# Kernel optimization log

Hardware: AMD Instinct MI355X
Metric: run time of the kernel (lower is better)

## Reference

```python
"""Hybrid chunk-causal streaming-encoder trunk: DEPTH layers of one parallel-branch mixer sub-layer.

Each layer: h = RMSNorm(x); one combined input projection of h whose columns are split among
  A) stick-breaking attention (4 heads x 128, no positional encoding, strictly causal),
  B) multi-head latent attention (8 heads, low-rank q / kv latents, decoupled shared rotary key,
     per-head QK RMS-norm, block-causal chunk mask),
  C) RWKV-7 time mixing (8 heads x 64, data-dependent decay, vector-valued in-context state update),
  plus a SiLU gate path per branch and three D_MODEL-wide sigmoid merge gates.
Each branch output * SiLU(gate) is projected to D_MODEL, the three are merged by per-channel
sigmoid gates, then one output projection is added to the residual stream.

Input x: (BATCH, SEQ, D_MODEL) float32. Output: (BATCH, SEQ, D_MODEL).
"""
import jax, jax.numpy as jnp
from jax import lax

D_MODEL = 2048
BATCH = 2
SEQ = 4096
DEPTH = 2

CHUNK = 64
Q_BLOCK = 128
EPS = 1e-6

SB_HEADS = 4
SB_HEAD_DIM = 128
SB_WIDTH = SB_HEADS * SB_HEAD_DIM

MLA_HEADS = 8
MLA_NOPE = 128
MLA_ROPE = 64
MLA_QK = MLA_NOPE + MLA_ROPE
MLA_V = 128
MLA_WIDTH = MLA_HEADS * MLA_V
Q_LORA = 512
KV_LORA = 512
ROPE_THETA = 10000.0

RW_HEADS = 8
RW_HEAD_DIM = 64
RW_WIDTH = RW_HEADS * RW_HEAD_DIM
DECAY_LORA = 64
ICL_LORA = 64
RW_GN_EPS = 64e-5
RW_SHIFT_WIDTH = 3 * RW_WIDTH + DECAY_LORA + ICL_LORA

N_BRANCH = 3
SB_COLS = 4 * SB_WIDTH
MLA_COLS = Q_LORA + KV_LORA + MLA_ROPE + MLA_WIDTH
RW_COLS = RW_SHIFT_WIDTH + RW_WIDTH
GATE_COLS = N_BRANCH * D_MODEL
N_IN = SB_COLS + MLA_COLS + RW_COLS + GATE_COLS


def rms_norm(x, g, eps=EPS):
    xf = x.astype(jnp.float32)
    y = xf * lax.rsqrt(jnp.mean(xf * xf, axis=-1, keepdims=True) + eps)
    return (y * g.astype(jnp.float32)).astype(x.dtype)


def split_cols(t, sizes):
    out, start = [], 0
    for n in sizes:
        out.append(t[..., start:start + n])
        start += n
    return out


def rope(x, pos):
    half = x.shape[-1] // 2
    freqs = ROPE_THETA ** (-jnp.arange(half, dtype=jnp.float32) / half)
    ang = pos.astype(jnp.float32)[:, None] * freqs[None, :]
    cos = jnp.cos(ang)[None, :, None, :]
    sin = jnp.sin(ang)[None, :, None, :]
    x1, x2 = x[..., :half], x[..., half:]
    return jnp.concatenate([x1 * cos - x2 * sin, x1 * sin + x2 * cos], axis=-1).astype(x.dtype)


def stick_breaking_attention(q, k, v):
    S, Dh = q.shape[1], q.shape[-1]
    scale = Dh ** -0.5
    outs = []
    for i in range(S // Q_BLOCK):
        q0, q1 = i * Q_BLOCK, (i + 1) * Q_BLOCK
        z = jnp.einsum('bqhd,bkhd->bhqk', q[:, q0:q1], k[:, :q1]).astype(jnp.float32) * scale
        t_pos = q0 + jnp.arange(Q_BLOCK)
        s_pos = jnp.arange(q1)
        causal = s_pos[None, :] < t_pos[:, None]
        log_beta = jax.nn.log_sigmoid(z)
        log_fail = jnp.where(causal, log_beta - z, 0.0)
        between = lax.cumsum(log_fail, axis=3, reverse=True) - log_fail
        w = jnp.where(causal, jnp.exp(log_beta + between), 0.0)
        outs.append(jnp.einsum('bhqk,bkhd->bqhd', w.astype(v.dtype), v[:, :q1]))
    return jnp.concatenate(outs, axis=1)


def chunk_causal_softmax_attention(q, k, v):
    S, Dh = q.shape[1], q.shape[-1]
    scale = Dh ** -0.5
    outs = []
    for i in range(S // Q_BLOCK):
        q0, q1 = i * Q_BLOCK, (i + 1) * Q_BLOCK
        s = jnp.einsum('bqhd,bkhd->bhqk', q[:, q0:q1], k[:, :q1]).astype(jnp.float32) * scale
        t_chunk = (q0 + jnp.arange(Q_BLOCK)) // CHUNK
        s_chunk = jnp.arange(q1) // CHUNK
        mask = s_chunk[None, :] <= t_chunk[:, None]
        p = jax.nn.softmax(jnp.where(mask, s, -jnp.inf), axis=-1)
        outs.append(jnp.einsum('bhqk,bkhd->bqhd', p.astype(v.dtype), v[:, :q1]))
    return jnp.concatenate(outs, axis=1)


def rwkv7_scan(r, decay, k, v, a_vec, b_vec):
    B, S, H, N = r.shape

    def step(state, inp):
        r_t, w_t, k_t, v_t, a_t, b_t = inp
        sa = jnp.einsum('bhij,bhj->bhi', state, a_t)
        state = (state * w_t[:, :, None, :] + sa[..., None] * b_t[:, :, None, :]
                 + v_t[..., None] * k_t[:, :, None, :])
        return state, jnp.einsum('bhij,bhj->bhi', state, r_t)

    xs = tuple(jnp.moveaxis(t, 1, 0) for t in (r, decay, k, v, a_vec, b_vec))
    state0 = jnp.zeros((B, H, N, N), jnp.float32)
    _, out = lax.scan(step, state0, xs)
    return jnp.moveaxis(out, 0, 1)


def rwkv7_mixer(r, k, v, w_down, a_down, w0, w_up, a0, a_up, k_k, k_a, r_k, gn_g, gn_b):
    B, S, _ = r.shape
    dt = r.dtype
    f32 = jnp.float32
    heads = lambda t: t.astype(f32).reshape(B, S, RW_HEADS, RW_HEAD_DIM)
    w_log = -jax.nn.softplus(-(w0 + jnp.tanh(w_down) @ w_up).astype(f32)) - 0.5
    decay = jnp.exp(-jnp.exp(w_log))
    a = jax.nn.sigmoid((a0 + a_down @ a_up).astype(f32))
    kk = heads(k * k_k)
    kk = kk / jnp.maximum(jnp.sqrt(jnp.sum(kk * kk, axis=-1, keepdims=True)), 1e-12)
    k_mod = k.astype(f32) * (1.0 + (a - 1.0) * k_a.astype(f32))
    rh, kh, vh, ah = heads(r), heads(k_mod), heads(v), heads(a)
    o = rwkv7_scan(rh, heads(decay), kh, vh, -kk, kk * ah)
    mu = jnp.mean(o, axis=-1, keepdims=True)
    var = jnp.mean(jnp.square(o - mu), axis=-1, keepdims=True)
    o = ((o - mu) * lax.rsqrt(var + RW_GN_EPS)).reshape(B, S, RW_WIDTH)
    o = o * gn_g.astype(f32) + gn_b.astype(f32)
    bonus = jnp.sum(rh * kh * r_k.astype(f32), axis=-1, keepdims=True) * vh
    return (o + bonus.reshape(B, S, RW_WIDTH)).astype(dt)


def setup_inputs(seed: int = 0) -> dict:
    key = jax.random.key(seed)
    ks = iter(jax.random.split(key, 32))
    L = DEPTH
    nrm = lambda shape, scale: jax.random.normal(next(ks), shape, jnp.float32) * scale
    gain = lambda shape: 1.0 + 0.1 * jax.random.normal(next(ks), shape, jnp.float32)
    return {
        "x": nrm((BATCH, SEQ, D_MODEL), 1.0),
        "norm_g": gain((L, D_MODEL)),
        "w_in": nrm((L, D_MODEL, N_IN), D_MODEL ** -0.5),
        "mla_q_norm_g": gain((L, Q_LORA)),
        "mla_kv_norm_g": gain((L, KV_LORA)),
        "mla_w_uq": nrm((L, Q_LORA, MLA_HEADS * MLA_QK), Q_LORA ** -0.5),
        "mla_w_ukv": nrm((L, KV_LORA, MLA_HEADS * (MLA_NOPE + MLA_V)), KV_LORA ** -0.5),
        "mla_qn_g": gain((L, MLA_QK)),
        "mla_kn_g": gain((L, MLA_QK)),
        "rw_mu": jax.random.uniform(next(ks), (L, RW_SHIFT_WIDTH), jnp.float32),
        "rw_w0": jax.random.uniform(next(ks), (L, RW_WIDTH), jnp.float32, minval=-6.0, maxval=-1.0),
        "rw_w_up": nrm((L, DECAY_LORA, RW_WIDTH), 0.5 * DECAY_LORA ** -0.5),
        "rw_a0": nrm((L, RW_WIDTH), 0.5),
        "rw_a_up": nrm((L, ICL_LORA, RW_WIDTH), ICL_LORA ** -0.5),
        "rw_k_k": 0.85 + 0.05 * jax.random.normal(next(ks), (L, RW_WIDTH), jnp.float32),
        "rw_k_a": 1.0 + 0.05 * jax.random.normal(next(ks), (L, RW_WIDTH), jnp.float32),
        "rw_r_k": nrm((L, RW_HEADS, RW_HEAD_DIM), 0.1),
        "rw_gn_g": gain((L, RW_WIDTH)),
        "rw_gn_b": nrm((L, RW_WIDTH), 0.02),
        "w_br_sb": nrm((L, SB_WIDTH, D_MODEL), SB_WIDTH ** -0.5),
        "w_br_mla": nrm((L, MLA_WIDTH, D_MODEL), MLA_WIDTH ** -0.5),
        "w_br_rw": nrm((L, RW_WIDTH, D_MODEL), RW_WIDTH ** -0.5),
        "w_out": nrm((L, D_MODEL, D_MODEL), D_MODEL ** -0.5),
    }


def reference(x, norm_g, w_in, mla_q_norm_g, mla_kv_norm_g, mla_w_uq, mla_w_ukv, mla_qn_g, mla_kn_g,
              rw_mu, rw_w0, rw_w_up, rw_a0, rw_a_up, rw_k_k, rw_k_a, rw_r_k, rw_gn_g, rw_gn_b,
              w_br_sb, w_br_mla, w_br_rw, w_out):
    B, S, _ = x.shape
    pos = jnp.arange(S)
    for l in range(DEPTH):
        h = rms_norm(x, norm_g[l])
        p = h @ w_in[l]
        p_sb, p_mla, p_rw, p_gate = split_cols(p, (SB_COLS, MLA_COLS, RW_COLS, GATE_COLS))

        sq, sk, sv, sg = split_cols(p_sb, (SB_WIDTH,) * 4)
        sbh = lambda t: t.reshape(B, S, SB_HEADS, SB_HEAD_DIM)
        y_sb = stick_breaking_attention(sbh(sq), sbh(sk), sbh(sv)).reshape(B, S, SB_WIDTH)
        y_sb = y_sb * jax.nn.silu(sg)

        c_q, c_kv, k_rope, mg = split_cols(p_mla, (Q_LORA, KV_LORA, MLA_ROPE, MLA_WIDTH))
        q = (rms_norm(c_q, mla_q_norm_g[l]) @ mla_w_uq[l]).reshape(B, S, MLA_HEADS, MLA_QK)
        kv = (rms_norm(c_kv, mla_kv_norm_g[l]) @ mla_w_ukv[l]).reshape(B, S, MLA_HEADS, MLA_NOPE + MLA_V)
        k_nope, v_m = kv[..., :MLA_NOPE], kv[..., MLA_NOPE:]
        k = jnp.concatenate(
            [k_nope, jnp.broadcast_to(k_rope[:, :, None, :], (B, S, MLA_HEADS, MLA_ROPE))], axis=-1)
        q = rms_norm(q, mla_qn_g[l])
        k = rms_norm(k, mla_kn_g[l])
        q = jnp.concatenate([q[..., :MLA_NOPE], rope(q[..., MLA_NOPE:], pos)], axis=-1)
        k = jnp.concatenate([k[..., :MLA_NOPE], rope(k[..., MLA_NOPE:], pos)], axis=-1)
        y_mla = chunk_causal_softmax_attention(q, k, v_m).reshape(B, S, MLA_WIDTH)
        y_mla = y_mla * jax.nn.silu(mg)

        rw_main, rg = split_cols(p_rw, (RW_SHIFT_WIDTH, RW_WIDTH))
        prev = jnp.pad(rw_main, ((0, 0), (1, 0), (0, 0)))[:, :-1]
        rw_main = rw_main + rw_mu[l] * (prev - rw_main)
        rr, rk, rv, wd, ad = split_cols(rw_main, (RW_WIDTH,) * 3 + (DECAY_LORA, ICL_LORA))
        y_rw = rwkv7_mixer(rr, rk, rv, wd, ad, rw_w0[l], rw_w_up[l], rw_a0[l], rw_a_up[l],
                           rw_k_k[l], rw_k_a[l], rw_r_k[l], rw_gn_g[l], rw_gn_b[l])
        y_rw = y_rw * jax.nn.silu(rg)

        g_sb, g_mla, g_rw = split_cols(jax.nn.sigmoid(p_gate), (D_MODEL,) * N_BRANCH)
        merged = (g_sb * (y_sb @ w_br_sb[l]) + g_mla * (y_mla @ w_br_mla[l])
                  + g_rw * (y_rw @ w_br_rw[l]))
        x = x + merged @ w_out[l]
    return x
```

## Files before the change

kernel.hip:

```cpp
#include <hip/hip_runtime.h>
#include <hip/hip_cooperative_groups.h>
#include <cstdio>
#include <cstdint>
namespace cg = cooperative_groups;

#define LAS __attribute__((address_space(3)))
typedef unsigned short bf16_t;
typedef short bf16x8 __attribute__((ext_vector_type(8)));
typedef short s16x4 __attribute__((ext_vector_type(4)));
typedef float f32x2 __attribute__((ext_vector_type(2)));
typedef float f32x4 __attribute__((ext_vector_type(4)));
typedef float f32x16 __attribute__((ext_vector_type(16)));
typedef unsigned u32x4 __attribute__((ext_vector_type(4)));
typedef unsigned u32x2 __attribute__((ext_vector_type(2)));

constexpr int T = 8192, S = 4096, DM = 2048, NP = 12800;
constexpr int PRW_LD = 1792;
constexpr int PC_SBQ = 0, PC_SBK = 512, PC_SBV = 1024, PC_SBG = 1536, PC_CQ = 2048, PC_CKV = 2560, PC_KR = 3072, PC_MG = 3328,
              PC_RG = 6144, PC_GATE = 6656;
constexpr float EPS = 1e-6f;
constexpr float CQ_MLA = 0.10411754627697264f;
constexpr float SCALE_SB = 0.08838834764831845f;

constexpr size_t MiB = 1u << 20;
// ... 189 lines not shown
}


__device__ __forceinline__ void grid_bar(unsigned* cnt, unsigned target) {
    asm volatile("s_waitcnt vmcnt(0) lgkmcnt(0)" ::: "memory");
    __syncthreads();
    if (threadIdx.x == 0) {
        __builtin_amdgcn_fence(__ATOMIC_RELEASE, "agent");
        asm volatile("s_waitcnt vmcnt(0)" ::: "memory");
        __hip_atomic_fetch_add(cnt, 1u, __ATOMIC_RELAXED, __HIP_MEMORY_SCOPE_AGENT);
        while (__hip_atomic_load(cnt, __ATOMIC_RELAXED, __HIP_MEMORY_SCOPE_AGENT) < target) __builtin_amdgcn_s_sleep(1);
        __builtin_amdgcn_fence(__ATOMIC_ACQUIRE, "agent");
        asm volatile("s_waitcnt vmcnt(0)" ::: "memory");
    }
    __syncthreads();
}

__device__ __forceinline__ int vblock(int c, int G) { return (G % 8 == 0) ? (c % 8) * (G / 8) + c / 8 : c; }

struct SchedA {
    const char* A; const char* B; int G, c;
    __device__ __forceinline__ bool next(int i, GUnit& u) const {
        constexpr int nM = 32, nN = 50, nwg = nM * nN, NXCD = 8, WGM = 8;
        const long L = (long)i * G + c; if (L >= nwg) return false;
        int wgid = (int)L; { const int q = nwg / NXCD, r = nwg % NXCD, xcd = wgid % NXCD, off = wgid / NXCD; wgid = (xcd < r ? xcd * (q + 1) : r * (q + 1) + (xcd - r) * q) + off; }
        const int nig = WGM * nN, gid = wgid / nig, fm = gid * WGM, gsz = (nM - fm) < WGM ? (nM - fm) : WGM;
        u.pm = fm + ((wgid % nig) % gsz); u.pn = (wgid % nig) / gsz; u.nt = 32; u.aux = 0;
        u.A = A + (size_t)u.pm * 256 * DM * 2; u.B = B + (size_t)u.pn * 256 * DM * 2; return true;
    }
};
struct SchedA2 {
    const char* A; const char* B; int first, stride, limit;
    __device__ __forceinline__ bool next(int i, GUnit& u) const {
        constexpr int nM = 32, nN = 43, nwg = nM * nN, NXCD = 8, WGM = 8;
        const int L = first + i * stride; if (L >= limit) return false;
        int wgid = L; { const int q = nwg / NXCD, r = nwg % NXCD, xcd = wgid % NXCD, off = wgid / NXCD; wgid = (xcd < r ? xcd * (q + 1) : r * (q + 1) + (xcd - r) * q) + off; }
        const int nig = WGM * nN, gid = wgid / nig, fm = gid * WGM, gsz = (nM - fm) < WGM ? (nM - fm) : WGM;
        u.pm = fm + ((wgid % nig) % gsz); const int pn = (wgid % nig) / gsz; u.pn = pn < 17 ? pn : pn + 7; u.nt = 32; u.aux = 0;
        u.A = A + (size_t)u.pm * 256 * DM * 2; u.B = B + (size_t)u.pn * 256 * DM * 2; return true;
    }
};
struct SchedA1 {
    const char* A; const char* B; int G, vc, extra;
    __device__ __forceinline__ bool next(int i, GUnit& u) const {
        const int L = i * G + vc; if (L >= 224 + extra) return false;
        if (L >= 224) { SchedA2 s2{A, B, 43 * 32 - 32 + (L - 224), 1 << 20, 43 * 32}; return s2.next(0, u); }
        u.pm = L / 7; u.pn = 17 + L % 7; u.nt = 32; u.aux = 0;
        u.A = A + (size_t)u.pm * 256 * DM * 2; u.B = B + (size_t)u.pn * 256 * DM * 2; return true;
    }
};
struct SchedB {
    const char* P; const char* Wq; const char* Wkv; int G, vc;
    __device__ __forceinline__ bool next(int i, GUnit& u) const {
        const int L = i * G + vc; if (L >= 512) return false;
        const int isq = (L < 256), l2 = L & 255; u.pm = l2 >> 3; u.pn = l2 & 7; u.nt = 8; u.aux = isq ? 0 : 1;
        u.A = P + ((size_t)u.pm * 256 * NP + (isq ? PC_CQ : PC_CKV)) * 2; u.B = (isq ? Wq : Wkv) + (size_t)u.pn * 256 * 512 * 2; return true;
    }
};
struct SchedD {
    const char* Y; const char* W; int G, vc;
    __device__ __forceinline__ bool next(int i, GUnit& u) const {
        const int tile = i * G + vc; if (tile >= 256) return false;
        u.pm = tile >> 3; u.pn = tile & 7; u.aux = 0; u.nt = 32;
        u.A = Y + (size_t)u.pm * 256 * DM * 2; u.B = W + (size_t)u.pn * 256 * DM * 2; return true;
    }
};
struct SchedE {
    const char* A; const char* B; int G, vc;
    __device__ __forceinline__ bool next(int i, GUnit& u) const {
        const int tile = i * G + vc; if (tile >= 256) return false;
        u.pm = tile >> 3; u.pn = tile & 7; u.aux = 0; u.nt = 32;
        u.A = A + (size_t)u.pm * 256 * DM * 2; u.B = B + (size_t)u.pn * 256 * DM * 2; return true;
    }
};

struct EpiA {
    static constexpr bool HAS_MID = false;
    bf16_t* P; float* PRW; const float* ssqx; float* ssq_cq; float* ssq_ckv; float* ssq_kr;
    __device__ __forceinline__ void operator()(const f32x4 (&acc)[2][2][4][2], const GUnit& u, int wr, int wc, int fr, int fq) const {
        const int pn = u.pn;
        const int kind = (pn < 6) ? 0 : (pn < 8) ? 1 : (pn < 13) ? 0 : (pn < 17) ? 1 : (pn < 24) ? 3 : (pn < 26) ? 1 : 2;
        float* ssq = (pn >= 8 && pn < 10) ? ssq_cq : (pn >= 10 && pn < 12) ? ssq_ckv : (pn == 12) ? ssq_kr : nullptr;
        const int row0 = u.pm * 256 + wr * 64 + fr;
        float rsv[2][4];
#pragma unroll
        for (int ai = 0; ai < 2; ++ai)
#pragma unroll
            for (int m = 0; m < 4; ++m) rsv[ai][m] = ssqx[row0 + ai * 128 + m * 16];
#pragma unroll
        for (int ai = 0; ai < 2; ++ai)
#pragma unroll
            for (int m = 0; m < 4; ++m) rsv[ai][m] = rsqrtf(rsv[ai][m] * (1.f / 2048.f) + EPS);
#pragma unroll
        for (int ai = 0; ai < 2; ++ai)
#pragma unroll
            for (int m = 0; m < 4; ++m) {
                const int row = row0 + ai * 128 + m * 16;
                const float rs = rsv[ai][m];
                float sq = 0.f;
#pragma unroll
                for (int bj = 0; bj < 2; ++bj) {
                    f32x4 v0 = acc[ai][bj][m][0] * rs, v1 = acc[ai][bj][m][1] * rs;
                    const int cl = bj * 128 + wc * 32 + 8 * fq;
                    if (kind == 3) {
                        float* o = PRW + (size_t)row * PRW_LD + (pn - 17) * 256 + cl;
                        *(f32x4*)o = v0; *(f32x4*)(o + 4) = v1;
                    } else {
                        if (ssq) sq += (v0[0] * v0[0] + v0[1] * v0[1]) + (v0[2] * v0[2] + v0[3] * v0[3]) + (v1[0] * v1[0] + v1[1] * v1[1]) + (v1[2] * v1[2] + v1[3] * v1[3]);
                        if (kind == 1) {
#pragma unroll
                            for (int e = 0; e < 4; ++e) { v0[e] = fsilu(v0[e]); v1[e] = fsilu(v1[e]); }
                        } else if (kind == 2) {
#pragma unroll
                            for (int e = 0; e < 4; ++e) { v0[e] = fsigmoid(v0[e]); v1[e] = fsigmoid(v1[e]); }
                        }
                        u32x4 w; w.x = cvtpk(v0[0], v0[1]); w.y = cvtpk(v0[2], v0[3]); w.z = cvtpk(v1[0], v1[1]); w.w = cvtpk(v1[2], v1[3]);
                        *(u32x4*)(P + (size_t)row * NP + pn * 256 + cl) = w;
                    }
                }
                if (ssq) { sq += __shfl_xor(sq, 16); sq += __shfl_xor(sq, 32); if (fq == 0) atomicAdd(ssq + row, sq); }
            }
    }
};

struct EpiB {
    static constexpr bool HAS_MID = false;
    bf16_t* Qf; bf16_t* Kf; bf16_t* Vf; const bf16_t* P; const float* ssq_cq; const float* ssq_ckv; const float* ssq_kr;
    const float* qn_g; const float* kn_g; const float* rope; LAS float* scr;
    __device__ __forceinline__ void operator()(const f32x4 (&acc)[2][2][4][2], const GUnit& u, int wr, int wc, int fr, int fq) const {
        const int h = u.pn; const bool isq = (u.aux == 0);
        const float* ssqA = isq ? ssq_cq : ssq_ckv;
        LAS float* part = scr; LAS float* rstdL = scr + 1024;
        const int row0 = u.pm * 256 + wr * 64 + fr;
        float sv[2][4], krv[2][4];
#pragma unroll
        for (int ai = 0; ai < 2; ++ai)
#pragma unroll
            for (int m = 0; m < 4; ++m) { const int row = row0 + ai * 128 + m * 16; sv[ai][m] = ssqA[row]; krv[ai][m] = isq ? 0.f : ssq_kr[row]; }
#pragma unroll
        for (int ai = 0; ai < 2; ++ai)
#pragma unroll
            for (int m = 0; m < 4; ++m) sv[ai][m] = rsqrtf(sv[ai][m] * (1.f / 512.f) + EPS);
#pragma unroll
        for (int ai = 0; ai < 2; ++ai)
#pragma unroll
            for (int m = 0; m < 4; ++m) {
                const float s = sv[ai][m];
                float sq = 0.f;
#pragma unroll
                for (int bj = 0; bj < 2; ++bj) {
                    if (!isq && bj == 1) continue;
                    const f32x4 v0 = acc[ai][bj][m][0] * s, v1 = acc[ai][bj][m][1] * s;
                    sq += (v0[0] * v0[0] + v0[1] * v0[1]) + (v0[2] * v0[2] + v0[3] * v0[3]) + (v1[0] * v1[0] + v1[1] * v1[1]) + (v1[2] * v1[2] + v1[3] * v1[3]);
                }
                sq += __shfl_xor(sq, 16); sq += __shfl_xor(sq, 32);
                if (fq == 0) part[(ai * 128 + wr * 64 + m * 16 + fr) * 4 + wc] = sq;
                __builtin_amdgcn_sched_barrier(0);
            }
        LDS_WAIT(); PG8_BAR;
        const float* gq = isq ? qn_g : kn_g;
        const int c0 = wc * 32 + 8 * fq;
        f32x4 g0 = *(const f32x4*)(gq + c0), g1 = *(const f32x4*)(gq + c0 + 4);
        const int j = 4 * wc + fq;
        f32x4 gr1 = (f32x4){0.f, 0.f, 0.f, 0.f}, gr2 = gr1;
        if (isq && wc < 2) { gr1 = *(const f32x4*)(qn_g + 128 + 4 * j); gr2 = *(const f32x4*)(qn_g + 160 + 4 * j); }
#pragma unroll
        for (int ai = 0; ai < 2; ++ai)
#pragma unroll
            for (int m = 0; m < 4; ++m) {
                const int rl = ai * 128 + wr * 64 + m * 16 + fr, row = u.pm * 256 + rl;
                const f32x4 pp = *(const LAS f32x4*)(part + rl * 4);
                float tot = (pp[0] + pp[1]) + (pp[2] + pp[3]);
                if (!isq) tot += krv[ai][m];
                const float rstd = rsqrtf(tot * (1.f / 192.f) + EPS);
                const float s = sv[ai][m];
                if (isq) {
                    const float f = s * rstd * CQ_MLA;
                    { const f32x4 v0 = acc[ai][0][m][0] * f * g0, v1 = acc[ai][0][m][1] * f * g1;
                      u32x4 w; w.x = cvtpk(v0[0], v0[1]); w.y = cvtpk(v0[2], v0[3]); w.z = cvtpk(v1[0], v1[1]); w.w = cvtpk(v1[2], v1[3]);
                      *(u32x4*)(Qf + (size_t)row * 1536 + h * 192 + c0) = w; }
                    if (wc < 2) {
                        const int pos = row & (S - 1);
                        const f32x4 cs = *(const f32x4*)(rope + pos * 32 + 4 * j), sn = *(const f32x4*)(rope + S * 32 + pos * 32 + 4 * j);
                        const f32x4 x1 = acc[ai][1][m][0] * f * gr1, x2 = acc[ai][1][m][1] * f * gr2;
                        const f32x4 y1 = x1 * cs - x2 * sn, y2 = x1 * sn + x2 * cs;
                        u32x4 w; w.x = cvtpk(y1[0], y1[1]); w.y = cvtpk(y1[2], y1[3]); w.z = cvtpk(y2[0], y2[1]); w.w = cvtpk(y2[2], y2[3]);
                        *(u32x4*)(Qf + (size_t)row * 1536 + h * 192 + 128 + 8 * j) = w;
                    }
                } else {
                    if (wc == 0 && fq == 0) rstdL[rl] = rstd;
                    const float f = s * rstd;
                    { const f32x4 v0 = acc[ai][0][m][0] * f * g0, v1 = acc[ai][0][m][1] * f * g1;
                      u32x4 w; w.x = cvtpk(v0[0], v0[1]); w.y = cvtpk(v0[2], v0[3]); w.z = cvtpk(v1[0], v1[1]); w.w = cvtpk(v1[2], v1[3]);
                      *(u32x4*)(Kf + (size_t)row * 1536 + h * 192 + c0) = w; }
                    { const f32x4 v0 = acc[ai][1][m][0] * s, v1 = acc[ai][1][m][1] * s;
                      u32x4 w; w.x = cvtpk(v0[0], v0[1]); w.y = cvtpk(v0[2], v0[3]); w.z = cvtpk(v1[0], v1[1]); w.w = cvtpk(v1[2], v1[3]);
                      *(u32x4*)(Vf + (size_t)row * 1024 + h * 128 + c0) = w; }
                }
                __builtin_amdgcn_sched_barrier(0);
            }
        if (!isq) {
            LDS_WAIT(); PG8_BAR;
            int tid = fr + 16 * fq + 64 * (wr * 4 + wc);
            const int rl = tid >> 1, jj0 = (tid & 1) * 4, row = u.pm * 256 + rl, pos = row & (S - 1);
            const float rstd = rstdL[rl];
            const bf16_t* kr = P + (size_t)row * NP + PC_KR;
#pragma unroll
            for (int jj = 0; jj < 4; ++jj) {
                const int j2 = jj0 + jj;
                const u32x2 a = *(const u32x2*)(kr + 4 * j2), b = *(const u32x2*)(kr + 32 + 4 * j2);
                const f32x4 ga = *(const f32x4*)(kn_g + 128 + 4 * j2), gb = *(const f32x4*)(kn_g + 160 + 4 * j2);
                const f32x4 cs = *(const f32x4*)(rope + pos * 32 + 4 * j2), sn = *(const f32x4*)(rope + S * 32 + pos * 32 + 4 * j2);
                const f32x4 x1 = (f32x4){bflo(a.x), bfhi(a.x), bflo(a.y), bfhi(a.y)} * rstd * ga, x2 = (f32x4){bflo(b.x), bfhi(b.x), bflo(b.y), bfhi(b.y)} * rstd * gb;
                const f32x4 y1 = x1 * cs - x2 * sn, y2 = x1 * sn + x2 * cs;
                u32x4 w; w.x = cvtpk(y1[0], y1[1]); w.y = cvtpk(y1[2], y1[3]); w.z = cvtpk(y2[0], y2[1]); w.w = cvtpk(y2[2], y2[3]);
                *(u32x4*)(Kf + (size_t)row * 1536 + h * 192 + 128 + 8 * j2) = w;
            }
        }
    }
};

struct EpiD {
    static constexpr bool HAS_MID = true;
    static constexpr float GMIN = 1e-5f;
    bf16_t* Mb; const bf16_t* P;
    __device__ __forceinline__ void mid(f32x4 (&acc)[2][2][4][2], const GUnit& u, int t, int wr, int wc, int fr, int fq) const {
        const int from = (t == 8) ? 0 : 1; const int row0 = u.pm * 256 + wr * 64 + fr;
        const int col0 = u.pn * 256 + wc * 32 + 8 * fq;
#pragma unroll
        for (int ai = 0; ai < 2; ++ai) {
            u32x4 ga[4][2], gb[4][2];
#pragma unroll
            for (int m = 0; m < 4; ++m)
#pragma unroll
                for (int bj = 0; bj < 2; ++bj) {
                    const bf16_t* gp = P + (size_t)(row0 + ai * 128 + m * 16) * NP + PC_GATE + from * 2048 + col0 + bj * 128;
                    ga[m][bj] = *(const u32x4*)gp; gb[m][bj] = *(const u32x4*)(gp + 2048);
                }
#pragma unroll
            for (int m = 0; m < 4; ++m)
#pragma unroll
                for (int bj = 0; bj < 2; ++bj) {
                    const u32x4 a_ = ga[m][bj], b_ = gb[m][bj];
                    f32x4 r0, r1;
                    r0[0] = fmaxf(bflo(a_.x), GMIN) * __builtin_amdgcn_rcpf(fmaxf(bflo(b_.x), GMIN)); r0[1] = fmaxf(bfhi(a_.x), GMIN) * __builtin_amdgcn_rcpf(fmaxf(bfhi(b_.x), GMIN));
                    r0[2] = fmaxf(bflo(a_.y), GMIN) * __builtin_amdgcn_rcpf(fmaxf(bflo(b_.y), GMIN)); r0[3] = fmaxf(bfhi(a_.y), GMIN) * __builtin_amdgcn_rcpf(fmaxf(bfhi(b_.y), GMIN));
                    r1[0] = fmaxf(bflo(a_.z), GMIN) * __builtin_amdgcn_rcpf(fmaxf(bflo(b_.z), GMIN)); r1[1] = fmaxf(bfhi(a_.z), GMIN) * __builtin_amdgcn_rcpf(fmaxf(bfhi(b_.z), GMIN));
                    r1[2] = fmaxf(bflo(a_.w), GMIN) * __builtin_amdgcn_rcpf(fmaxf(bflo(b_.w), GMIN)); r1[3] = fmaxf(bfhi(a_.w), GMIN) * __builtin_amdgcn_rcpf(fmaxf(bfhi(b_.w), GMIN));
                    acc[ai][bj][m][0] *= r0; acc[ai][bj][m][1] *= r1;
                }
            __builtin_amdgcn_sched_barrier(0);
        }
    }
    __device__ __forceinline__ void operator()(const f32x4 (&acc)[2][2][4][2], const GUnit& u, int wr, int wc, int fr, int fq) const {
        const int row0 = u.pm * 256 + wr * 64 + fr;
#pragma unroll
        for (int ai = 0; ai < 2; ++ai) {
            u32x4 gv[4][2];
#pragma unroll
            for (int m = 0; m < 4; ++m)
#pragma unroll
                for (int bj = 0; bj < 2; ++bj) gv[m][bj] = *(const u32x4*)(P + (size_t)(row0 + ai * 128 + m * 16) * NP + PC_GATE + 2 * 2048 + u.pn * 256 + bj * 128 + wc * 32 + 8 * fq);
#pragma unroll
            for (int m = 0; m < 4; ++m) {
                const int row = row0 + ai * 128 + m * 16;
#pragma unroll
                for (int bj = 0; bj < 2; ++bj) {
                    const int col = u.pn * 256 + bj * 128 + wc * 32 + 8 * fq;
                    const u32x4 g = gv[m][bj];
                    const f32x4 v0 = acc[ai][bj][m][0] * (f32x4){fmaxf(bflo(g.x), GMIN), fmaxf(bfhi(g.x), GMIN), fmaxf(bflo(g.y), GMIN), fmaxf(bfhi(g.y), GMIN)};
                    const f32x4 v1 = acc[ai][bj][m][1] * (f32x4){fmaxf(bflo(g.z), GMIN), fmaxf(bfhi(g.z), GMIN), fmaxf(bflo(g.w), GMIN), fmaxf(bfhi(g.w), GMIN)};
                    u32x4 w; w.x = cvtpk(v0[0], v0[1]); w.y = cvtpk(v0[2], v0[3]); w.z = cvtpk(v1[0], v1[1]); w.w = cvtpk(v1[2], v1[3]);
                    *(u32x4*)(Mb + (size_t)row * DM + col) = w;
                }
            }
        }
    }
};

struct EpiE {
    static constexpr bool HAS_MID = false;
    const float* xin; float* xout; bf16_t* xb; float* ssq; bool dry;
    __device__ __forceinline__ void operator()(const f32x4 (&acc)[2][2][4][2], const GUnit& u, int wr, int wc, int fr, int fq) const {
        const int row0 = u.pm * 256 + wr * 64 + fr;
#pragma unroll
        for (int ai = 0; ai < 2; ++ai)
#pragma unroll
            for (int m = 0; m < 4; ++m) {
                const int row = row0 + ai * 128 + m * 16; float sq = 0.f;
#pragma unroll
                for (int bj = 0; bj < 2; ++bj) {
                    const int col = u.pn * 256 + bj * 128 + wc * 32 + 8 * fq;
                    const float* xp = xin + (size_t)row * DM + col;
                    const f32x4 v0 = acc[ai][bj][m][0] + *(const f32x4*)xp, v1 = acc[ai][bj][m][1] + *(const f32x4*)(xp + 4);
                    float* op = xout + (size_t)row * DM + col;
                    *(f32x4*)op = v0; *(f32x4*)(op + 4) = v1;
                    if (ssq) {
                        sq += (v0[0] * v0[0] + v0[1] * v0[1]) + (v0[2] * v0[2] + v0[3] * v0[3]) + (v1[0] * v1[0] + v1[1] * v1[1]) + (v1[2] * v1[2] + v1[3] * v1[3]);
                        u32x4 w; w.x = cvtpk(v0[0], v0[1]); w.y = cvtpk(v0[2], v0[3]); w.z = cvtpk(v1[0], v1[1]); w.w = cvtpk(v1[2], v1[3]);
                        *(u32x4*)(xb + (size_t)row * DM + col) = w;
                    }
                }
                if (ssq && !dry) { sq += __shfl_xor(sq, 16); sq += __shfl_xor(sq, 32); if (fq == 0) atomicAdd(ssq + row, sq); }
            }
    }
};

__device__ __forceinline__ int tr_srcmap(int kind, int n);
__device__ __forceinline__ void transpose_one(const float* W, int ldw, int Ndst, bf16_t* WT, int ldd, int kofs, const float* kscale, int kind,
                                              LAS float* scr, int it, int lane) {
    const int nblk = Ndst / 32;
    const int kb = it / nblk, nb = it % nblk, k0 = 64 * kb, n0 = 32 * nb;
    const int sc = tr_srcmap(kind, n0 + (lane & 31));
    float tv[32];
    const float* wp = W + (size_t)(k0 + (lane >> 5)) * ldw + (sc >= 0 ? sc : 0);
#pragma unroll
    for (int i = 0; i < 32; ++i) tv[i] = __builtin_nontemporal_load(wp + (size_t)(2 * i) * ldw);
    if (kscale) {
#pragma unroll
        for (int i = 0; i < 32; ++i) tv[i] *= kscale[k0 + 2 * i + (lane >> 5)];
    }
#pragma unroll
    for (int i = 0; i < 32; ++i) scr[(2 * i + (lane >> 5)) * 33 + (lane & 31)] = (sc >= 0) ? tv[i] : 0.f;
    LDS_WAIT(); asm volatile("" ::: "memory");
    const int c = lane & 7;
#pragma unroll
    for (int j = 0; j < 4; ++j) { const int n = (lane >> 3) + 8 * j; const LAS float* s = scr + (8 * c) * 33 + n;
        u32x4 o; o.x = pk2(s[0 * 33], s[1 * 33]); o.y = pk2(s[2 * 33], s[3 * 33]); o.z = pk2(s[4 * 33], s[5 * 33]); o.w = pk2(s[6 * 33], s[7 * 33]);
        *(u32x4*)(WT + (size_t)(n0 + n) * ldd + kofs + k0 + 8 * c) = o; }
    LDS_WAIT(); asm volatile("" ::: "memory");
}
struct MapId { __device__ __forceinline__ int operator()(int n) const { return n; } };
struct MapIn { __device__ __forceinline__ int operator()(int n) const {
    if (n < 3072) return n;
    if (n < 3328) return (n - 3072 < 64) ? n : -1;
    if (n < 4352) return n - 3328 + 3136;
    if (n < 5888) return n - 4352 + 4160;
    if (n < 6144) return (n - 5888 < 128) ? 5696 + (n - 5888) : -1;
    if (n < 6656) return n - 6144 + 5824;
    return n - 6656 + 6336; } };
struct MapUq { __device__ __forceinline__ int operator()(int n) const {
    const int h = n >> 8, p = n & 255;
    if (p < 128) return h * 192 + p;
    if (p < 192) { const int j = (p - 128) >> 3, e = (p - 128) & 7; return h * 192 + 128 + (e >> 2) * 32 + 4 * j + (e & 3); }
    return -1; } };

__device__ __forceinline__ int tr_srcmap(int kind, int n) { return kind == 1 ? MapIn()(n) : (kind == 2 ? MapUq()(n) : n); }

__device__ __forceinline__ void sincos_acc(float ang, float& sn, float& cs) {
    const double x = (double)ang;
    const double rev = x * 0.15915494309189535;
    const double fr = rev - __builtin_rint(rev);
    const double r = fr * 6.283185307179586476925;
    const double r2 = r * r;
    double ts = 1.0, ss = 1.0, tc = 1.0, sc2 = 1.0;
#pragma unroll
    for (int k = 1; k <= 13; ++k) { tc = -tc * r2 * (1.0 / (double)((2 * k - 1) * (2 * k))); sc2 += tc; ts = -ts * r2 * (1.0 / (double)((2 * k) * (2 * k + 1))); ss += ts; }
    sn = (float)(r * ss); cs = (float)sc2;
}
// ... 409 lines not shown
    const int G = gridDim.x, bx = blockIdx.x, vc = vblock(bx, G);
    const int gw = bx * 8 + wave, ngw = G * 8;
    unsigned char* ws = a.ws;
    float* ctl = (float*)(ws + WS_CTL);
    float* rope = (float*)(ws + WS_ROPE);
    bf16_t* xb = (bf16_t*)(ws + WS_XB); bf16_t* P = (bf16_t*)(ws + WS_P); float* PRW = (float*)(ws + WS_PRW);
    bf16_t* Qf = (bf16_t*)(ws + WS_QF); bf16_t* Kf = (bf16_t*)(ws + WS_KF); bf16_t* Vf = (bf16_t*)(ws + WS_VF);
    float* SCN = (float*)(ws + WS_SCN); float* OSC = (float*)(ws + WS_OSC); bf16_t* ycat = (bf16_t*)(ws + WS_YCAT);
    float* M32 = (float*)(ws + WS_MRG32); bf16_t* Mb = (bf16_t*)(ws + WS_MRGB);
    const float* x_in = a.in[0];
    int ph = 0;
#define PH_ON() (ph >= a.ph_lo && ph < a.ph_hi)
    volatile LAS unsigned* xb_st = (volatile LAS unsigned*)(lds + LDS_BYTES - 16);
    if (tid < 4) xb_st[tid] = 0u;
    __syncthreads();
    XcdBarrier xbar = xcd_barrier_post((unsigned*)(ws + WS_CTL) + CTL_QUEUE + 32768, xb_st);
#define GBAR() xcd_barrier(xbar)
    if (a.ph_lo < 0) grid.sync();
#define SEAM() do { if (ph + 1 > a.ph_lo && ph + 1 < a.ph_hi) { GBAR(); } ++ph; } while (0)

    for (int rep = 0; rep < (((DUPMASK) & 1) ? 2 : 1); ++rep) { if (rep) GBAR(); if (PH_ON() && (PHMASK & 1)) {
        LAS float* scr = (LAS float*)(lds + wave * 8704);
        {
            constexpr int I_IN = 32 * 400, I_UQ = 8 * 64, I_UKV = 8 * 64, I_SB = 8 * 64, I_MLA = 16 * 64, I_RW = 8 * 64, I_OUT = 32 * 64;
            constexpr int I_LAYER = I_IN + I_UQ + I_UKV + I_SB + I_MLA + I_RW + I_OUT;
            for (int it = gw; it < 2 * I_LAYER; it += ngw) {
                const int l = it >= I_LAYER; int r = it - l * I_LAYER;
                bf16_t* wbr = (bf16_t*)(ws + WS_WBR) + (size_t)l * DM * DM;
                if (r < I_IN) { transpose_one(a.in[2] + (size_t)l * DM * 12480, 12480, NP, (bf16_t*)(ws + WS_WIN) + (size_t)l * NP * DM, DM, 0, a.in[1] + l * DM, 1, scr, r, lane); continue; } r -= I_IN;
                if (r < I_OUT) { transpose_one(a.in[22] + (size_t)l * DM * DM, DM, DM, (bf16_t*)(ws + WS_WOUT) + (size_t)l * DM * DM, DM, 0, nullptr, 0, scr, r, lane); continue; } r -= I_OUT;
                if (r < I_MLA) { transpose_one(a.in[20] + (size_t)l * 1024 * DM, DM, DM, wbr, DM, 512, nullptr, 0, scr, r, lane); continue; } r -= I_MLA;
                if (r < I_UQ) { transpose_one(a.in[5] + (size_t)l * 512 * 1536, 1536, 2048, (bf16_t*)(ws + WS_WUQ) + (size_t)l * 2048 * 512, 512, 0, a.in[3] + l * 512, 2, scr, r, lane); continue; } r -= I_UQ;
                if (r < I_UKV) { transpose_one(a.in[6] + (size_t)l * 512 * 2048, 2048, 2048, (bf16_t*)(ws + WS_WUKV) + (size_t)l * 2048 * 512, 512, 0, a.in[4] + l * 512, 0, scr, r, lane); continue; } r -= I_UKV;
                if (r < I_SB) { transpose_one(a.in[19] + (size_t)l * 512 * DM, DM, DM, wbr, DM, 0, nullptr, 0, scr, r, lane); continue; } r -= I_SB;
                transpose_one(a.in[21] + (size_t)l * 512 * DM, DM, DM, wbr, DM, 1536, nullptr, 0, scr, r, lane);
            }
        }
        for (int m = gw; m < T; m += ngw) {
            const f32x4* xr = (const f32x4*)(x_in + (size_t)m * DM) + lane; float sq = 0.f;
            u32x2* o8 = (u32x2*)(xb + (size_t)m * DM) + lane;
#pragma unroll
            for (int j = 0; j < 8; ++j) { const f32x4 v = __builtin_nontemporal_load(xr + 64 * j); sq += (v[0] * v[0] + v[1] * v[1]) + (v[2] * v[2] + v[3] * v[3]);
                u32x2 w; w.x = pk2(v[0], v[1]); w.y = pk2(v[2], v[3]); o8[64 * j] = w; }
            sq = wave_sum(sq);
            if (lane == 0) ctl[CTL_SSQX + m] = sq;
        }
        for (int e = bx * 512 + tid; e < S * 32; e += G * 512) {
            const int pos = e >> 5, i = e & 31;
            double f = 1.0; for (int k = 0; k < i; ++k) f *= 0.7498942093324559;
            const float ff = (float)f, ang = (float)pos * ff;
            float sn, cs; sincos_acc(ang, sn, cs);
            rope[e] = cs; rope[S * 32 + e] = sn;
        }
    } }
    SEAM();

    for (int l = 0; l < 2; ++l) {
        float* ssqx = ctl + CTL_SSQX + l * T; float* ssq_cq = ctl + CTL_SSQCQ + l * T; float* ssq_ckv = ctl + CTL_SSQCKV + l * T; float* ssq_kr = ctl + CTL_SSQKR + l * T;
        if (PH_ON()) {
            SchedA1 Sd{(const char*)xb, (const char*)((bf16_t*)(ws + WS_WIN) + (size_t)l * NP * DM), G, vc, (G == 256) ? 32 : 0};
            EpiA E{P, PRW, ssqx, ssq_cq, ssq_ckv, ssq_kr};
            pg8::gemm_phase(lds, DM, DM, Sd, E);
        }
        SEAM();
        if (PH_ON()) {
            RwParams rp{PRW, a.in[9] + l * 1664, a.in[10] + l * 512, a.in[11] + (size_t)l * 64 * 512, a.in[12] + l * 512, a.in[13] + (size_t)l * 64 * 512,
                        a.in[14] + l * 512, a.in[15] + l * 512, SCN};
            for (int tile = bx; tile < 256; tile += G) rw_prep_mfma(lds, rp, tile);
        }
        SEAM();
        for (int rep = 0; rep < 1; ++rep) { if (PH_ON()) {
            const int nscan = (G == 256) ? 64 : 0;
            constexpr int A2_MAIN = 43 * 32 - 32;
            unsigned* sbar = (unsigned*)(ws + WS_CTL) + CTL_QUEUE + 2048;
            const unsigned nsub = (unsigned)(G - nscan);
            if (bx < nscan) {
                rw_scan(lds, SCN, OSC, ((bx & 15) << 2) | (bx >> 4));
                {
                    const int bh = bx & 15, rgq = bx >> 4, hb = bh >> 3, hh = bh & 7;
                    grid_bar((unsigned*)(ws + WS_CTL) + CTL_QUEUE + 4096 + 64 * bh, 4u * (unsigned)(l + 1));
                    if (tid == 0) { while (__hip_atomic_load(sbar, __ATOMIC_RELAXED, __HIP_MEMORY_SCOPE_AGENT) < nsub * (unsigned)(2 * l + 1)) __builtin_amdgcn_s_sleep(8);
                                    __builtin_amdgcn_fence(__ATOMIC_ACQUIRE, "agent"); asm volatile("s_waitcnt vmcnt(0)" ::: "memory"); }
                    __syncthreads();
                    for (int i4 = wave * 8; i4 < 1024; i4 += 64) {
                        rw_finaliseN<8>(((hb * S + 1024 * rgq + i4) << 3) + hh, 8, a.in[17] + l * 512, a.in[18] + l * 512, a.in[16] + l * 512, OSC, SCN, P, ycat);
                    }
                }
                if (tid == 0) { while (__hip_atomic_load(sbar, __ATOMIC_RELAXED, __HIP_MEMORY_SCOPE_AGENT) < nsub * (unsigned)(2 * l + 2)) __builtin_amdgcn_s_sleep(8);
                                __builtin_amdgcn_fence(__ATOMIC_ACQUIRE, "agent"); asm volatile("s_waitcnt vmcnt(0)" ::: "memory"); }
                __syncthreads();
            } else {
                if (nscan == 0) { for (int sb = bx; sb < 64; sb += G) rw_scan(lds, SCN, OSC, sb); }
                {   SchedA2 Sd{(const char*)xb, (const char*)((bf16_t*)(ws + WS_WIN) + (size_t)l * NP * DM), bx - nscan, G - nscan, nscan ? A2_MAIN : 43 * 32};
                    EpiA E{P, PRW, ssqx, ssq_cq, ssq_ckv, ssq_kr};
                    pg8::gemm_phase(lds, DM, DM, Sd, E); }
                grid_bar(sbar, nsub * (unsigned)(2 * l + 1));
                {   SchedB Sd{(const char*)P, (const char*)((bf16_t*)(ws + WS_WUQ) + (size_t)l * 2048 * 512), (const char*)((bf16_t*)(ws + WS_WUKV) + (size_t)l * 2048 * 512), G - nscan, vblock(bx - nscan, G - nscan)};
                    EpiB E{Qf, Kf, Vf, P, ssq_cq, ssq_ckv, ssq_kr, a.in[7] + l * 192, a.in[8] + l * 192, rope, (LAS float*)(lds + LDS_SCR)};
                    pg8::gemm_phase(lds, NP, 512, Sd, E); }
                grid_bar(sbar, nsub * (unsigned)(2 * l + 2));
            }
            unsigned* queue = (unsigned*)(ws + WS_CTL) + CTL_QUEUE + l * 64 + rep * 32;
            LAS unsigned* ubox = (LAS unsigned*)(lds + LDS_SCR + 8192);
            for (;;) {
#if defined(DUPC_SCANONLY)
                if (rep) break;
#endif
                if (tid == 0) *ubox = atomicAdd(queue, 1u);
                __syncthreads();
                const unsigned u = *ubox;
                __syncthreads();
                if (u >= 384u) break;
                if (u < 256u) {
                    const int qb = 15 - (int)(u >> 4), bh = u & 15, b = bh >> 3, h = bh & 7;
                    const size_t t0 = (size_t)b * S + qb * 256, tb = (size_t)b * S;
#ifndef NO_MLA
                    attn_unit<192, false>(lds, Qf + t0 * 1536 + h * 192, 1536, Kf + tb * 1536 + h * 192, 1536, Vf + tb * 1024 + h * 128, 1024,
                                          P + t0 * NP + PC_MG + h * 128, NP, ycat + t0 * DM + 512 + h * 128, DM, qb);
#endif
                } else {
                    const unsigned u2 = u - 256u; const int qb = 15 - (int)(u2 >> 3), bh = u2 & 7, b = bh >> 2, h = bh & 3;
                    const size_t t0 = (size_t)b * S + qb * 256, tb = (size_t)b * S;
#ifndef NO_SB
                    attn_unit<128, true>(lds, P + t0 * NP + PC_SBQ + h * 128, NP, P + tb * NP + PC_SBK + h * 128, NP, P + tb * NP + PC_SBV + h * 128, NP,
                                         P + t0 * NP + PC_SBG + h * 128, NP, ycat + t0 * DM + h * 128, DM, qb);
#endif
                }
            }
        } }
        SEAM();
        if (PH_ON()) {
            if (G != 256) { for (int it0 = gw * 4; it0 < T * 8; it0 += ngw * 4) rw_finaliseN<4>(it0, 1, a.in[17] + l * 512, a.in[18] + l * 512, a.in[16] + l * 512, OSC, SCN, P, ycat); }
        }
        if (G != 256) { SEAM(); } else { ++ph; }
        for (int rep = 0; rep < (((DUPMASK) & 32) ? 2 : 1); ++rep) { if (rep) GBAR(); if (PH_ON() && (PHMASK & 32)) {
            SchedD Sd{(const char*)ycat, (const char*)((bf16_t*)(ws + WS_WBR) + (size_t)l * DM * DM), G, vc};
            EpiD E{Mb, P};
            pg8::gemm_phase(lds, DM, DM, Sd, E);
        } }
        SEAM();
        for (int rep = 0; rep < (((DUPMASK) & 64) ? 2 : 1); ++rep) { if (rep) GBAR(); if (PH_ON() && (PHMASK & 64)) {
            SchedE Sd{(const char*)Mb, (const char*)((bf16_t*)(ws + WS_WOUT) + (size_t)l * DM * DM), G, vc};
            if (rep && l == 1) break;
            EpiE E{l == 0 ? x_in : a.out, a.out, xb, l == 0 ? (ctl + CTL_SSQX + T) : nullptr, rep != 0};
            pg8::gemm_phase(lds, DM, DM, Sd, E);
        } }
        SEAM();
    }
}

#ifndef MK_MULTI
#define MK_MULTI 0
#endif
extern "C" void kernel_launch(void* const* d_in, const int* in_sizes, int n_in, void* d_out, int out_size, void* d_ws, size_t ws_size, hipStream_t stream) {
    static int grid = 0;
    if (grid == 0) {
        if (n_in != 23 || out_size != T * DM || ws_size < WS_END) { fprintf(stderr, "kernel_launch: unexpected shapes (n_in %d out %d ws %zu)\n", n_in, out_size, ws_size); grid = -1; return; }
        int dev = 0, cus = 0, per_cu = 0;
        (void)hipGetDevice(&dev);
        (void)hipDeviceGetAttribute(&cus, hipDeviceAttributeMultiprocessorCount, dev);
        (void)hipFuncSetAttribute((const void*)fwd, hipFuncAttributeMaxDynamicSharedMemorySize, LDS_BYTES);
        (void)hipOccupancyMaxActiveBlocksPerMultiprocessor(&per_cu, (const void*)fwd, 512, LDS_BYTES);
        if (per_cu < 1) per_cu = 1;
        grid = cus * per_cu;
    }
    if (grid < 0) return;
    (void)hipMemsetAsync((char*)d_ws + WS_CTL, 0, 1 * MiB, stream);
    Args a{};
// ... 12 lines not shown
```

Before: 1.982 ms.

## Software-pipeline RWKV finalise loads and inline per-row epilogue loads

The RWKV finalise step, run by the scan blocks, is rewritten inline with per-lane channel constants hoisted and a double-buffered register prefetch, so global loads for the next 8 tokens are issued while the current 8 are normalised and gated. Separately, two GEMM epilogues stop preloading rsqrt and gate values into register arrays and instead load them per row, which lowers register pressure at the cost of less load batching. The prefetch buffers add registers on the scan path.

```diff
diff --git a/kernel.hip b/kernel.hip
--- a/kernel.hip
+++ b/kernel.hip
@@ -295,21 +295,12 @@
         const int kind = (pn < 6) ? 0 : (pn < 8) ? 1 : (pn < 13) ? 0 : (pn < 17) ? 1 : (pn < 24) ? 3 : (pn < 26) ? 1 : 2;
         float* ssq = (pn >= 8 && pn < 10) ? ssq_cq : (pn >= 10 && pn < 12) ? ssq_ckv : (pn == 12) ? ssq_kr : nullptr;
         const int row0 = u.pm * 256 + wr * 64 + fr;
-        float rsv[2][4];
-#pragma unroll
-        for (int ai = 0; ai < 2; ++ai)
-#pragma unroll
-            for (int m = 0; m < 4; ++m) rsv[ai][m] = ssqx[row0 + ai * 128 + m * 16];
-#pragma unroll
-        for (int ai = 0; ai < 2; ++ai)
-#pragma unroll
-            for (int m = 0; m < 4; ++m) rsv[ai][m] = rsqrtf(rsv[ai][m] * (1.f / 2048.f) + EPS);
 #pragma unroll
         for (int ai = 0; ai < 2; ++ai)
 #pragma unroll
             for (int m = 0; m < 4; ++m) {
                 const int row = row0 + ai * 128 + m * 16;
-                const float rs = rsv[ai][m];
+                const float rs = rsqrtf(ssqx[row] * (1.f / 2048.f) + EPS);
                 float sq = 0.f;
 #pragma unroll
                 for (int bj = 0; bj < 2; ++bj) {
@@ -468,26 +459,20 @@
     __device__ __forceinline__ void operator()(const f32x4 (&acc)[2][2][4][2], const GUnit& u, int wr, int wc, int fr, int fq) const {
         const int row0 = u.pm * 256 + wr * 64 + fr;
 #pragma unroll
-        for (int ai = 0; ai < 2; ++ai) {
-            u32x4 gv[4][2];
-#pragma unroll
-            for (int m = 0; m < 4; ++m)
-#pragma unroll
-                for (int bj = 0; bj < 2; ++bj) gv[m][bj] = *(const u32x4*)(P + (size_t)(row0 + ai * 128 + m * 16) * NP + PC_GATE + 2 * 2048 + u.pn * 256 + bj * 128 + wc * 32 + 8 * fq);
+        for (int ai = 0; ai < 2; ++ai)
 #pragma unroll
             for (int m = 0; m < 4; ++m) {
                 const int row = row0 + ai * 128 + m * 16;
 #pragma unroll
                 for (int bj = 0; bj < 2; ++bj) {
                     const int col = u.pn * 256 + bj * 128 + wc * 32 + 8 * fq;
-                    const u32x4 g = gv[m][bj];
+                    const u32x4 g = *(const u32x4*)(P + (size_t)row * NP + PC_GATE + 2 * 2048 + col);
                     const f32x4 v0 = acc[ai][bj][m][0] * (f32x4){fmaxf(bflo(g.x), GMIN), fmaxf(bfhi(g.x), GMIN), fmaxf(bflo(g.y), GMIN), fmaxf(bfhi(g.y), GMIN)};
                     const f32x4 v1 = acc[ai][bj][m][1] * (f32x4){fmaxf(bflo(g.z), GMIN), fmaxf(bfhi(g.z), GMIN), fmaxf(bflo(g.w), GMIN), fmaxf(bfhi(g.w), GMIN)};
                     u32x4 w; w.x = cvtpk(v0[0], v0[1]); w.y = cvtpk(v0[2], v0[3]); w.z = cvtpk(v1[0], v1[1]); w.w = cvtpk(v1[2], v1[3]);
                     *(u32x4*)(Mb + (size_t)row * DM + col) = w;
                 }
             }
-        }
     }
 };
 
@@ -1063,8 +1048,29 @@
                     if (tid == 0) { while (__hip_atomic_load(sbar, __ATOMIC_RELAXED, __HIP_MEMORY_SCOPE_AGENT) < nsub * (unsigned)(2 * l + 1)) __builtin_amdgcn_s_sleep(8);
                                     __builtin_amdgcn_fence(__ATOMIC_ACQUIRE, "agent"); asm volatile("s_waitcnt vmcnt(0)" ::: "memory"); }
                     __syncthreads();
-                    for (int i4 = wave * 8; i4 < 1024; i4 += 64) {
-                        rw_finaliseN<8>(((hb * S + 1024 * rgq + i4) << 3) + hh, 8, a.in[17] + l * 512, a.in[18] + l * 512, a.in[16] + l * 512, OSC, SCN, P, ycat);
+                    {
+                        int tl = threadIdx.x; asm volatile("" : "+v"(tl)); const int ln = tl & 63, ch = hh * 64 + ln;
+                        const float gng_c = a.in[17][l * 512 + ch], gnb_c = a.in[18][l * 512 + ch], rk_c = a.in[16][l * 512 + ch];
+                        const size_t tq0 = (size_t)hb * S + 1024 * rgq;
+                        const float* osc_b = OSC + tq0 * 512 + ch; const float* scn_b = SCN + ((size_t)bh * S + 1024 * rgq) * 384 + ln;
+                        const bf16_t* g_b = P + tq0 * NP + PC_RG + ch; bf16_t* y_b = ycat + tq0 * DM + 1536 + ch;
+                        float ov0[8], rr0[8], kk0[8], vv0[8], gg0[8], ov1[8], rr1[8], kk1[8], vv1[8], gg1[8];
+#define FIN_LOAD(OV, RR, KK, VV, GG, tok) do { _Pragma("unroll") for (int q = 0; q < 8; ++q) { const size_t t_ = (size_t)((tok) + q); \
+        OV[q] = osc_b[t_ * 512]; RR[q] = scn_b[t_ * 384]; KK[q] = scn_b[t_ * 384 + 128]; VV[q] = scn_b[t_ * 384 + 320]; GG[q] = bf2f(g_b[t_ * NP]); } } while (0)
+#define FIN_COMP(OV, RR, KK, VV, GG, tok) do { _Pragma("unroll") for (int q = 0; q < 8; ++q) { \
+        const float mu = wsum64(OV[q]) * (1.f / 64.f), d = OV[q] - mu, var = wsum64(d * d) * (1.f / 64.f); \
+        const float y = d * __builtin_amdgcn_rsqf(var + 64e-5f) * gng_c + gnb_c; \
+        const float bonus = wsum64(RR[q] * KK[q] * rk_c) * VV[q]; \
+        y_b[(size_t)((tok) + q) * DM] = (bf16_t)(cvtpk((y + bonus) * GG[q], 0.f) & 0xffffu); } } while (0)
+                        FIN_LOAD(ov0, rr0, kk0, vv0, gg0, wave * 8);
+                        for (int i8 = wave * 8; i8 < 1024; i8 += 128) {
+                            FIN_LOAD(ov1, rr1, kk1, vv1, gg1, i8 + 64);
+                            FIN_COMP(ov0, rr0, kk0, vv0, gg0, i8);
+                            if (i8 + 128 < 1024) FIN_LOAD(ov0, rr0, kk0, vv0, gg0, i8 + 128);
+                            FIN_COMP(ov1, rr1, kk1, vv1, gg1, i8 + 64);
+                        }
+#undef FIN_LOAD
+#undef FIN_COMP
                     }
                 }
                 if (tid == 0) { while (__hip_atomic_load(sbar, __ATOMIC_RELAXED, __HIP_MEMORY_SCOPE_AGENT) < nsub * (unsigned)(2 * l + 2)) __builtin_amdgcn_s_sleep(8);
```

Measured after the change: 1.975 ms. Within noise of the previous version (-0.3%).
